# Kernel tuning notes

Measured on AMD Instinct MI355X. Metric: run time of the kernel, lower is better.

Reference implementation:

```python
import math
import jax
import jax.numpy as jnp
from jax import lax

D_MODEL = 1024
BATCH = 2
SEQ = 16384
DEPTH = 2

GRID_W = 64
CTX_LEN = 256
N_MOD = 9
D_FF = 2816
RMS_EPS = 1e-6
LN_EPS = 1e-5
F32 = jnp.float32
NEG_INF = -1e30

GLA_HEADS = 4
GLA_DK = 32
GLA_DV = 64
GLA_RANK = 16
GLA_GATE_TAU = 16.0
GLA_CHUNK = 64

NA_HEADS = 4
NA_DIM = 64
NA_ROWS = 8
NA_COLS = 16

DIFF_HEADS = 4
DIFF_DK = 32
DIFF_DV = 64
Q_BLOCK = 128
ROPE_BASE = 10000.0

CONV_CH = 256
CONV_K = 31

D_MIX = GLA_HEADS * GLA_DV + NA_HEADS * NA_DIM + DIFF_HEADS * DIFF_DV + CONV_CH
PROJ_SIZES = (GLA_HEADS * GLA_DK, GLA_HEADS * GLA_DK, GLA_HEADS * GLA_DV, GLA_HEADS * GLA_DV, GLA_RANK, GLA_RANK,
              NA_HEADS * NA_DIM, NA_HEADS * NA_DIM, NA_HEADS * NA_DIM,
              DIFF_HEADS * 2 * DIFF_DK, DIFF_HEADS * 2 * DIFF_DK, DIFF_HEADS * DIFF_DV,
              2 * CONV_CH)
D_PROJ = sum(PROJ_SIZES)


def rms_norm(x, w):
    xf = x.astype(F32)
    y = xf * lax.rsqrt(jnp.mean(xf * xf, axis=-1, keepdims=True) + RMS_EPS)
    return (y * w.astype(F32)).astype(x.dtype)


def layer_norm(x, g, b):
    xf = x.astype(F32)
    mu = jnp.mean(xf, axis=-1, keepdims=True)
    xc = xf - mu
    var = jnp.mean(xc * xc, axis=-1, keepdims=True)
    return (xc * lax.rsqrt(var + LN_EPS) * g.astype(F32) + b.astype(F32)).astype(x.dtype)


def modulate(x, shift, scale):
    return x * (1.0 + scale) + shift


def swiglu(h, w13, w2):
    a, u = jnp.split(h @ w13, 2, axis=-1)
    return (jax.nn.silu(a) * u) @ w2


def split_projection(z):
    offsets, acc = [], 0
    for s in PROJ_SIZES[:-1]:
        acc += s
        offsets.append(acc)
    return jnp.split(z, offsets, axis=-1)


def axial_rope_tables(seq, dim):
    t = jnp.arange(seq)
    row = (t // GRID_W).astype(F32)
    col = (t % GRID_W).astype(F32)
    half = dim // 2
    inv = 1.0 / (ROPE_BASE ** (jnp.arange(0, half, 2, dtype=F32) / half))
    ang_r = row[:, None] * inv
    ang_c = col[:, None] * inv
    ang = jnp.concatenate([ang_r, ang_r, ang_c, ang_c], axis=-1)
    return jnp.cos(ang), jnp.sin(ang)


def apply_rope(x, cos, sin):
    half = x.shape[-1] // 2

    def rot(u):
        u1, u2 = jnp.split(u, 2, axis=-1)
        return jnp.concatenate([-u2, u1], axis=-1)

    rotated = jnp.concatenate([rot(x[..., :half]), rot(x[..., half:])], axis=-1)
    cos = cos[None, :, None, :].astype(x.dtype)
    sin = sin[None, :, None, :].astype(x.dtype)
    return x * cos + rotated * sin


def softmax_attention(q, k, v):
    s = jnp.einsum('bqhd,bkhd->bhqk', q, k).astype(F32) * (q.shape[-1] ** -0.5)
    p = jax.nn.softmax(s, axis=-1).astype(v.dtype)
    return jnp.einsum('bhqk,bkhd->bqhd', p, v)


def gla_chunked(q, k, v, lg, s0):
    b_, l_, h_, dk = q.shape
    dv = v.shape[-1]
    n = l_ // GLA_CHUNK
    q, k, lg = [t.reshape(b_, n, GLA_CHUNK, h_, dk) for t in (q, k, lg)]
    v = v.reshape(b_, n, GLA_CHUNK, h_, dv)
    bcum = jnp.cumsum(lg, axis=2)
    blast = bcum[:, :, -1]
    q_in = q * jnp.exp(bcum)
    k_in = k * jnp.exp(-bcum)
    causal = jnp.tril(jnp.ones((GLA_CHUNK, GLA_CHUNK), dtype=bool))
    a = jnp.where(causal, jnp.einsum('bnihd,bnjhd->bnhij', q_in, k_in), 0.0)
    o_intra = jnp.einsum('bnhij,bnjhv->bnihv', a, v)
    k_out = k * jnp.exp(blast[:, :, None] - bcum)
    u = jnp.einsum('bnjhd,bnjhv->bnhdv', k_out, v)
    decay = jnp.exp(blast)

    def step(s, inp):
        dc, uc = inp
        return dc[..., None] * s + uc, s

    s_fin, s_prev = lax.scan(step, s0, (jnp.moveaxis(decay, 1, 0), jnp.moveaxis(u, 1, 0)))
    s_prev = jnp.moveaxis(s_prev, 0, 1)
    o_inter = jnp.einsum('bnihd,bnhdv->bnihv', q_in, s_prev)
    return (o_intra + o_inter).reshape(b_, l_, h_, dv), s_fin


def gla_final_state(k, v, lg):
    bcum = jnp.cumsum(lg, axis=1)
    kk = k * jnp.exp(bcum[:, -1:] - bcum)
    return jnp.einsum('blhd,blhv->bhdv', kk, v)


def gla_output(o, g, norm_w):
    b_, l_ = o.shape[:2]
    return rms_norm(o, norm_w).reshape(b_, l_, GLA_HEADS * GLA_DV) * jax.nn.silu(g)


def gla_group(px, pc, wa_f, ba_f, wa_b, ba_b, norm_w, ctx_out):
    def prep(p):
        q, k, v, g, a_f, a_b = p
        b_, l_ = q.shape[:2]
        q = q.reshape(b_, l_, GLA_HEADS, GLA_DK) * (GLA_DK ** -0.5)
        k = k.reshape(b_, l_, GLA_HEADS, GLA_DK)
        v = v.reshape(b_, l_, GLA_HEADS, GLA_DV)
        lg_f = (jax.nn.log_sigmoid(a_f @ wa_f + ba_f) / GLA_GATE_TAU).reshape(b_, l_, GLA_HEADS, GLA_DK)
        lg_b = (jax.nn.log_sigmoid(a_b @ wa_b + ba_b) / GLA_GATE_TAU).reshape(b_, l_, GLA_HEADS, GLA_DK)
        return q, k, v, g, lg_f, lg_b

    def flip(t):
        return jnp.flip(t, axis=1)

    qx, kx, vx, gx, fx, bx = prep(px)
    qc, kc, vc, gc, fc, bc = prep(pc)
    if ctx_out:
        zero = jnp.zeros((qc.shape[0], GLA_HEADS, GLA_DK, GLA_DV), qc.dtype)
        oc_f, sc_f = gla_chunked(qc, kc, vc, fc, zero)
        oc_b, sc_b = gla_chunked(flip(qc), flip(kc), flip(vc), flip(bc), zero)
        oc = gla_output(oc_f + flip(oc_b), gc, norm_w)
    else:
        sc_f = gla_final_state(kc, vc, fc)
        sc_b = gla_final_state(flip(kc), flip(vc), flip(bc))
        oc = None
    ox_f, _ = gla_chunked(qx, kx, vx, fx, sc_f)
    ox_b, _ = gla_chunked(flip(qx), flip(kx), flip(vx), flip(bx), sc_b)
    return gla_output(ox_f + flip(ox_b), gx, norm_w), oc


def neighborhood_attention(q, k, v, kc, vc, rpb, rows):
    b_, l_, h_, d = q.shape
    wr = min(NA_ROWS, rows)
    r = jnp.arange(rows)
    row_start = jnp.clip(r - wr // 2, 0, rows - wr)
    row_idx = row_start[:, None] + jnp.arange(wr)
    qg = q.reshape(b_, rows, GRID_W, h_, d) * (d ** -0.5)
    kg = k.reshape(b_, rows, GRID_W, h_, d)[:, row_idx]
    vg = v.reshape(b_, rows, GRID_W, h_, d)[:, row_idx]
    col = jnp.arange(GRID_W)
    col_start = jnp.clip(col - NA_COLS // 2, 0, GRID_W - NA_COLS)
    in_win = (col[None, :] >= col_start[:, None]) & (col[None, :] < col_start[:, None] + NA_COLS)
    row_off = row_idx - r[:, None] + (NA_ROWS - 1)
    col_off = jnp.clip(col[None, :] - col[:, None] + (NA_COLS - 1), 0, 2 * NA_COLS - 2)
    bias = rpb[:, row_off][..., col_off]
    bias = jnp.transpose(bias, (1, 0, 3, 2, 4)).astype(F32)
    s_win = jnp.einsum('brqhd,brikhd->brhqik', qg, kg).astype(F32) + bias
    s_win = jnp.where(in_win[:, None, :], s_win, NEG_INF)
    s_ctx = jnp.einsum('brqhd,bchd->brhqc', qg, kc).astype(F32)
    nwin = wr * GRID_W
    s = jnp.concatenate([s_win.reshape(b_, rows, h_, GRID_W, nwin), s_ctx], axis=-1)
    p = jax.nn.softmax(s, axis=-1).astype(v.dtype)
    p_win = p[..., :nwin].reshape(b_, rows, h_, GRID_W, wr, GRID_W)
    out = (jnp.einsum('brhqik,brikhd->brqhd', p_win, vg)
           + jnp.einsum('brhqc,bchd->brqhd', p[..., nwin:], vc))
    return out.reshape(b_, l_, h_ * d)


def na_group(px, pc, rpb, rows, ctx_out):
    def heads(p):
        b_, l_ = p[0].shape[:2]
        return [t.reshape(b_, l_, NA_HEADS, NA_DIM) for t in p]

    q, k, v = heads(px)
    qc, kc, vc = heads(pc)
    ox = neighborhood_attention(q, k, v, kc, vc, rpb, rows)
    if not ctx_out:
        return ox, None
    oc = softmax_attention(qc, kc, vc)
    return ox, oc.reshape(oc.shape[0], oc.shape[1], NA_HEADS * NA_DIM)


def diff_softmax_pair(q1, q2, k1, k2, v, lam):
    scale = DIFF_DK ** -0.5
    s1 = jnp.einsum('bqhd,bkhd->bhqk', q1, k1).astype(F32) * scale
    s2 = jnp.einsum('bqhd,bkhd->bhqk', q2, k2).astype(F32) * scale
    p = jax.nn.softmax(s1, axis=-1) - lam * jax.nn.softmax(s2, axis=-1)
    return jnp.einsum('bhqk,bkhd->bqhd', p.astype(v.dtype), v)


def diff_output(o, norm_w, lambda_init):
    b_, l_ = o.shape[:2]
    return (rms_norm(o, norm_w) * (1.0 - lambda_init)).reshape(b_, l_, DIFF_HEADS * DIFF_DV)


def diff_group(px, pc, lq1, lk1, lq2, lk2, norm_w, lambda_init, cos, sin, ctx_out):
    def heads(p):
        q, k, v = p
        b_, l_ = q.shape[:2]
        q = q.reshape(b_, l_, DIFF_HEADS, 2, DIFF_DK)
        k = k.reshape(b_, l_, DIFF_HEADS, 2, DIFF_DK)
        return q[..., 0, :], q[..., 1, :], k[..., 0, :], k[..., 1, :], v.reshape(b_, l_, DIFF_HEADS, DIFF_DV)

    q1, q2, k1, k2, v = heads(px)
    q1, q2, k1, k2 = [apply_rope(t, cos, sin) for t in (q1, q2, k1, k2)]
    q1c, q2c, k1c, k2c, vc = heads(pc)
    lam = (jnp.exp(jnp.sum(lq1.astype(F32) * lk1.astype(F32)))
           - jnp.exp(jnp.sum(lq2.astype(F32) * lk2.astype(F32))) + lambda_init)
    k1a = jnp.concatenate([k1c, k1], axis=1)
    k2a = jnp.concatenate([k2c, k2], axis=1)
    va = jnp.concatenate([vc, v], axis=1)
    b_, l_ = q1.shape[:2]
    nb = l_ // Q_BLOCK

    def blocks(t):
        return jnp.swapaxes(t.reshape(b_, nb, Q_BLOCK, DIFF_HEADS, DIFF_DK), 0, 1)

    o = lax.map(lambda qs: diff_softmax_pair(qs[0], qs[1], k1a, k2a, va, lam), (blocks(q1), blocks(q2)))
    o = jnp.swapaxes(o, 0, 1).reshape(b_, l_, DIFF_HEADS, DIFF_DV)
    ox = diff_output(o, norm_w, lambda_init)
    if not ctx_out:
        return ox, None
    return ox, diff_output(diff_softmax_pair(q1c, q2c, k1c, k2c, vc, lam), norm_w, lambda_init)


def conformer_conv(z, dw, dw_b, ln_g, ln_b, pw, pw_b):
    a, gte = jnp.split(z, 2, axis=-1)
    u = a * jax.nn.sigmoid(gte)
    u = lax.conv_general_dilated(u, dw[:, None, :], window_strides=(1,),
                                 padding=[(CONV_K // 2, CONV_K // 2)],
                                 dimension_numbers=('NWC', 'WIO', 'NWC'),
                                 feature_group_count=CONV_CH) + dw_b
# ... rest of the reference not shown
```

## Files before the change

kernel.hip:

```cpp
#include <hip/hip_runtime.h>
#include <hip/hip_cooperative_groups.h>
#include <cstdio>
#include <cstdint>
namespace cg = cooperative_groups;
#define MK_PER_PHASE 0
namespace pg8 {
#define PG8_LAS __attribute__((address_space(3)))
typedef unsigned short bf16_t;
typedef short bf16x8 __attribute__((ext_vector_type(8)));
typedef float f32x4 __attribute__((ext_vector_type(4)));
typedef unsigned u32x4 __attribute__((ext_vector_type(4)));
constexpr int BM = 256, BK = 64, HALF = 128, HTB = HALF * BK * 2  , STAGE_BYTES = 8 * HTB, NXCD = 8, WGM = 8;

__host__ __device__ __forceinline__ int lds_byte(int r, int c) { const int st = (r >> 4) * 2 + (c >> 5), rr = r & 15, cc = c & 31, ob = rr * 64 + cc * 2; return st * 1024 + (ob ^ (((ob >> 9) & 1) << 5)); }
__host__ __device__ __forceinline__ void stage_rc(int b, int& R, int& C) { const int st = b / 1024, sb = b % 1024, swz = sb ^ (((sb >> 9) & 1) << 5); R = (st >> 1) * 16 + swz / 64; C = (st & 1) * 32 + (swz % 64) / 2; }
__host__ __device__ __forceinline__ int perm32(int rho) { const int n = rho >> 4, i = rho & 15; return 8 * (i >> 2) + 4 * n + (i & 3); }

struct Unit { int pm, pn; };
struct Gemm { const bf16_t* A; const bf16_t* Bt; int M, N, K; };

struct StaticOrder {
    int nM, nN, nwg, G, c;
    __host__ __device__ void init(int M, int N, int G_, int c_) { nM = M / BM; nN = N / BM; nwg = nM * nN; G = G_; c = c_; }
    __host__ __device__ bool next(int i, Unit& u) const {
// ... 176 lines not shown
        for (int ai = 0; ai < 2; ++ai)
#pragma unroll
            for (int m = 0; m < 4; ++m) {
                u16* rowp = O + (size_t)(row0 + ai * 128 + m * 16) * DFF + col0;
                const f32x4 a0 = acc[ai][0][m][0], a1 = acc[ai][0][m][1], u0 = acc[ai][1][m][0], u1 = acc[ai][1][m][1];
                float h[8];
#pragma unroll
                for (int e = 0; e < 4; ++e) { h[e] = silu_f(a0[e]) * u0[e]; h[4 + e] = silu_f(a1[e]) * u1[e]; }
                u32x4 w; w.x = pg8::cvt_pk_bf16(h[0], h[1]); w.y = pg8::cvt_pk_bf16(h[2], h[3]); w.z = pg8::cvt_pk_bf16(h[4], h[5]); w.w = pg8::cvt_pk_bf16(h[6], h[7]);
                *(u32x4*)rowp = w;
            }
    }
};
struct EpiResid {
    static constexpr bool PERM = false, AFTER_DRAIN = false;
    float* hx; float* hc; const float* gate0;
    float coef;
    __device__ __forceinline__ void operator()(const f32x4 (&acc)[2][2][4][2], const pg8::Unit& u, int wr, int wc, int fr, int fq) const {
        const int g = u.pm < 64 ? 0 : (u.pm < 128 ? 1 : 2);
        float* base = (u.pm < 128) ? (hx + (size_t)u.pm * 256 * D) : (hc + (size_t)(u.pm - 128) * 256 * D);
        const int row0 = wr * 64 + fr, col0 = u.pn * 256 + wc * 32 + 4 * fq;
        const float* gate = gate0 + (size_t)g * 9 * D;
        f32x4 gv[2][2];
#pragma unroll
        for (int bj = 0; bj < 2; ++bj)
#pragma unroll
            for (int n = 0; n < 2; ++n) gv[bj][n] = *(const f32x4*)(gate + col0 + bj * 128 + n * 16) * coef;
#pragma unroll
        for (int ai = 0; ai < 2; ++ai)
#pragma unroll
            for (int m = 0; m < 4; ++m) {
                float* rowp = base + (size_t)(row0 + ai * 128 + m * 16) * D + col0;
#pragma unroll
                for (int bj = 0; bj < 2; ++bj)
#pragma unroll
                    for (int n = 0; n < 2; ++n) { f32x4* p = (f32x4*)(rowp + bj * 128 + n * 16); *p = *p + gv[bj][n] * acc[ai][bj][m][n]; }
            }
    }
};
struct EpiProj {
    static constexpr bool PERM = true, AFTER_DRAIN = false;
    u16* O;
    __device__ __forceinline__ void operator()(const f32x4 (&acc)[2][2][4][2], const pg8::Unit& u, int wr, int wc, int fr, int fq) const {
        const int row0 = u.pm * 256 + wr * 64 + fr, col0 = u.pn * 256 + wc * 32 + 8 * fq;
#pragma unroll
        for (int ai = 0; ai < 2; ++ai)
#pragma unroll
            for (int m = 0; m < 4; ++m) {
                u16* rowp = O + (size_t)(row0 + ai * 128 + m * 16) * DPROJ;
#pragma unroll
                for (int bj = 0; bj < 2; ++bj) {
// ... 90 lines not shown
                transpose_item(a.in[I_WIN] + (size_t)l * D * DPROJ, DPROJ, (u16*)(a.ws + WS_WIN) + (size_t)l * NPROJ * D, D, kb * 64, nb * 32, nb * 32, scr, lane); continue; }
            r -= 2 * IIN;
            if (r < 2 * IOUT) { const int l = r / IOUT; r -= l * IOUT; const int kb = r / 32, nb = r % 32;
                transpose_item(a.in[I_WOUT] + (size_t)l * D * D, D, (u16*)(a.ws + WS_WOUT) + (size_t)l * D * D, D, kb * 64, nb * 32, nb * 32, scr, lane); continue; }
            r -= 2 * IOUT;
            { const int l = r / IPW; r -= l * IPW; const int kb = r / 8, nb = r % 8;
                transpose_item(a.in[I_CPW] + (size_t)l * 256 * 256, 256, (u16*)(a.ws + WS_PWT) + (size_t)l * 256 * 256, 256, kb * 64, nb * 32, nb * 32, scr, lane); }
        }
    }
}

__device__ __forceinline__ void phase_norm(const Args& a, int layer, int which, int M, bool first) {
    int tid = threadIdx.x; asm volatile("" : "+v"(tid)); const int lane = tid & 63, wave = tid >> 6;
    const float* nw = a.in[which == 0 ? I_NF1 : (which == 1 ? I_NMIX : I_NF2)] + (size_t)layer * D;
    u16* A = (u16*)(a.ws + WS_A);
    for (int row = blockIdx.x * 8 + wave; row < M; row += gridDim.x * 8) {
        const float* src = first ? ((row < MX) ? a.in[I_X] + (size_t)row * D : a.in[I_CTX] + (size_t)(row - MX) * D) : hrow(a, row);
        const int g = row < SEQ ? 0 : (row < MX ? 1 : 2);
        const float* sh = modp(a, layer, g, 3 * which), * scl = modp(a, layer, g, 3 * which + 1);
        f32x4 v[4]; float ss = 0.f;
#pragma unroll
        for (int j = 0; j < 4; ++j) { v[j] = ((const f32x4*)src)[lane + 64 * j]; ss += (v[j].x * v[j].x + v[j].y * v[j].y) + (v[j].z * v[j].z + v[j].w * v[j].w); }
        if (first) { f32x4* hd = (f32x4*)hrow(a, row);
#pragma unroll
            for (int j = 0; j < 4; ++j) hd[lane + 64 * j] = v[j]; }
        const float rstd = rsqrtf(wave_sum(ss) * (1.0f / D) + 1e-6f);
        u32x2* o = (u32x2*)(A + (size_t)row * D);
#pragma unroll
        for (int j = 0; j < 4; ++j) {
            const f32x4 w4 = ((const f32x4*)nw)[lane + 64 * j], s4 = ((const f32x4*)scl)[lane + 64 * j], b4 = ((const f32x4*)sh)[lane + 64 * j];
            const f32x4 y = (v[j] * rstd) * w4 * (s4 + 1.0f) + b4;
            u32x2 p; p.x = pk2(y.x, y.y); p.y = pk2(y.z, y.w); o[lane + 64 * j] = p;
        }
    }
}
__device__ __forceinline__ void phase_final(const Args& a) {
    int tid = threadIdx.x; asm volatile("" : "+v"(tid)); const int lane = tid & 63, wave = tid >> 6;
    const float* nw = a.in[I_FNORM];
    for (int row = blockIdx.x * 8 + wave; row < MX; row += gridDim.x * 8) {
        f32x4* p = (f32x4*)(a.out + (size_t)row * D);
        f32x4 v[4]; float ss = 0.f;
#pragma unroll
        for (int j = 0; j < 4; ++j) { v[j] = p[lane + 64 * j]; ss += (v[j].x * v[j].x + v[j].y * v[j].y) + (v[j].z * v[j].z + v[j].w * v[j].w); }
        const float rstd = rsqrtf(wave_sum(ss) * (1.0f / D) + 1e-6f);
#pragma unroll
        for (int j = 0; j < 4; ++j) p[lane + 64 * j] = (v[j] * rstd) * ((const f32x4*)nw)[lane + 64 * j];
    }
}

__device__ __forceinline__ void prep_unit(const Args& a, int layer, int unit, uchar* lds) {
    int tid = threadIdx.x; asm volatile("" : "+v"(tid)); const int b = unit / NCH, c = unit % NCH;
    u16* P = (u16*)(a.ws + WS_X);
    unsigned* ctl = (unsigned*)(a.ws + WS_CTL) + layer * 64;
    unsigned* lmax = (unsigned*)lds;
    u16* T = (u16*)(lds + 256);
    if (tid < 12) lmax[tid] = 0u;
    __syncthreads();
    const float* tr = (const float*)(a.ws + WS_MISC);
    {
        const int tk = tid >> 3, row = row_of(b, c, tk);
        const int t = (c - 4) * 64 + tk, gr = t >> 6, gc = t & 63;
#pragma unroll
        for (int e = 0; e < 2; ++e) {
            const int id = (tid & 7) * 2 + e, isk = id >> 3, h = (id >> 1) & 3, s = id & 1;
            u16* p = P + (size_t)row * DPROJ + C_DQ + isk * 256 + h * 64 + s * 32;
            bf16x8 raw[4];
#pragma unroll
            for (int q = 0; q < 4; ++q) raw[q] = ((const bf16x8*)p)[q];
            float x[32];
#pragma unroll
            for (int q = 0; q < 4; ++q)
#pragma unroll
                for (int i = 0; i < 8; ++i) x[q * 8 + i] = bf2f((u16)raw[q][i]);
            if (c >= 4) {
#pragma unroll
                for (int j = 0; j < 8; ++j) {
                    const float cr = tr[(gr * 8 + j) * 2], sr = tr[(gr * 8 + j) * 2 + 1], cc = tr[4096 + (gc * 8 + j) * 2], sc = tr[4096 + (gc * 8 + j) * 2 + 1];
                    const float x0 = x[j], x1 = x[j + 8], y0 = x[16 + j], y1 = x[24 + j];
                    x[j] = x0 * cr - x1 * sr; x[j + 8] = x1 * cr + x0 * sr;
                    x[16 + j] = y0 * cc - y1 * sc; x[24 + j] = y1 * cc + y0 * sc;
                }
                u32x4 o[4];
#pragma unroll
// ... 35 lines not shown
            for (int q = 0; q < 4; ++q) {
                u32x4 o; unsigned w[4];
#pragma unroll
                for (int i = 0; i < 4; ++i) { const int t0 = hf * 32 + q * 8 + i * 2; w[i] = (unsigned)T[t0 * 264 + r] | ((unsigned)T[(t0 + 1) * 264 + r] << 16); }
                o.x = w[0]; o.y = w[1]; o.z = w[2]; o.w = w[3];
                ((u32x4*)dst)[q] = o;
            }
        }
    }
    __syncthreads();
    if (tid < 8) atomicMax(&ctl[(b * 4 + (tid >> 1)) * 2 + (tid & 1)], lmax[tid]);
    else if (tid < 12) atomicMax(&ctl[16 + b * 4 + (tid - 8)], lmax[tid]);
    __syncthreads();
}

template <int dir> __device__ __forceinline__ void gla_bcum(const Args& a, int layer, const u16* prow, int h, int lane, float (&bc)[32]) {
    const float* wa = a.in[dir ? I_WAB : I_WAF] + (size_t)layer * 16 * 128 + h * 32;
    const float* ba = a.in[dir ? I_BAB : I_BAF] + (size_t)layer * 128 + h * 32;
    const bf16x8 r0 = *(const bf16x8*)(prow + C_AF + dir * 16), r1 = *(const bf16x8*)(prow + C_AF + dir * 16 + 8);
    float av[16];
#pragma unroll
    for (int i = 0; i < 8; ++i) { av[i] = bf2f((u16)r0[i]); av[8 + i] = bf2f((u16)r1[i]); }
#pragma unroll
    for (int d = 0; d < 32; ++d) {
        float z = ba[d];
#pragma unroll
        for (int r = 0; r < 16; ++r) z += av[r] * wa[r * 128 + d];
        const float ls = fminf(z, 0.f) - __logf(1.0f + __expf(-fabsf(z)));
        bc[d] = ls * (1.0f / 16.0f);
        if ((d & 3) == 3) __builtin_amdgcn_sched_barrier(0);
    }
#pragma unroll
    for (int off = 1; off < 64; off <<= 1) {
#pragma unroll
// ... 1 lines not shown
            if (dir == 0) { const float t = __shfl_up(bc[d], off); if (lane >= off) bc[d] += t; }
            else { const float t = __shfl_down(bc[d], off); if (lane + off < 64) bc[d] += t; }
        }
    }
}
__device__ __forceinline__ int gla_scan_idx(int dir, int c) { return dir == 0 ? c : ((c < 4) ? 3 - c : 263 - c); }

template <int dir> __device__ __forceinline__ void gla_g1_wave(const Args& a, int layer, int b, int c, int h, uchar* wlds, int lane) {
    asm volatile("" : "+v"(lane));
    const int fr = lane & 15, fq = lane >> 4;
    const u16* P = (const u16*)(a.ws + WS_X);
    const u16* prow = P + (size_t)row_of(b, c, lane) * DPROJ;
    u16* VT = (u16*)wlds;
    u16* KT = (u16*)(wlds + 8192);
    float* U = (float*)(a.ws + WS_U); float* DEC = (float*)(a.ws + WS_DEC);
    {
        bf16x8 vr[8];
#pragma unroll
        for (int q = 0; q < 8; ++q) vr[q] = ((const bf16x8*)(prow + C_GV + h * 64))[q];
#pragma unroll
        for (int q = 0; q < 8; ++q)
#pragma unroll
            for (int i = 0; i < 8; ++i) VT[(q * 8 + i) * 64 + lane] = (u16)vr[q][i];
    }
    float bc[32];
    gla_bcum<dir>(a, layer, prow, h, lane, bc);
    const int n = gla_scan_idx(dir, c);
    const size_t sidx = ((size_t)((b * 2 + dir) * 4 + h) * NCH + n);
    {
        f32x4* bcp = (f32x4*)((float*)(a.ws + WS_BC) + ((((size_t)((b * 2 + dir) * 4 + h) * NCH + c) * 64 + lane) * 32));
#pragma unroll
        for (int q = 0; q < 8; ++q) bcp[q] = (f32x4){bc[q * 4], bc[q * 4 + 1], bc[q * 4 + 2], bc[q * 4 + 3]};
    }
    {
        bf16x8 kr[4];
#pragma unroll
        for (int q = 0; q < 4; ++q) kr[q] = ((const bf16x8*)(prow + C_GK + h * 32))[q];
#pragma unroll
        for (int d = 0; d < 32; ++d) { const float bl = __shfl(bc[d], dir ? 0 : 63); KT[d * 64 + lane] = f2bf(bf2f((u16)kr[d >> 3][d & 7]) * __expf(bl - bc[d])); }
    }
    if (lane == (dir ? 0 : 63)) {
#pragma unroll
        for (int q = 0; q < 8; ++q) { f32x4 o;
#pragma unroll
            for (int e = 0; e < 4; ++e) o[e] = __expf(bc[q * 4 + e]);
            ((f32x4*)(DEC + sidx * 32))[q] = o; }
    }
    WAVE_SYNC();
    f32x4 acc[4][2];
#pragma unroll
    for (int dvb = 0; dvb < 4; ++dvb)
#pragma unroll
// ... 58 lines not shown
#pragma unroll
        for (int q = 0; q < 8; ++q)
#pragma unroll
            for (int i = 0; i < 8; ++i) VT[(q * 8 + i) * 64 + lane] = (u16)vr[q][i];
    }
    f32x4 O[4][4];
#pragma unroll
    for (int qb = 0; qb < 4; ++qb)
#pragma unroll
        for (int dvb = 0; dvb < 4; ++dvb) O[qb][dvb] = (f32x4){0.f, 0.f, 0.f, 0.f};
#pragma unroll
    for (int dir = 0; dir < 2; ++dir) {
        __builtin_amdgcn_sched_barrier(0);
        const int n = gla_scan_idx(dir, c);
        const float* sp = U + ((size_t)((b * 2 + dir) * 4 + h) * NCH + n) * 2048;
        u32x4 qpk[4], kpk[4];
        {
            const f32x4* bcp = (const f32x4*)((const float*)(a.ws + WS_BC) + ((((size_t)((b * 2 + dir) * 4 + h) * NCH + c) * 64 + lane) * 32));
#pragma unroll
            for (int q = 0; q < 4; ++q) {
                const bf16x8 qr = ((const bf16x8*)(prow + C_GQ + h * 32))[q], kr = ((const bf16x8*)(prow + C_GK + h * 32))[q];
                const f32x4 b0 = bcp[2 * q], b1 = bcp[2 * q + 1];
                float e[8];
#pragma unroll
                for (int i = 0; i < 4; ++i) { e[i] = __expf(b0[i]); e[4 + i] = __expf(b1[i]); }
                unsigned wq[4], wk[4];
#pragma unroll
                for (int i = 0; i < 4; ++i) {
                    wq[i] = pk2(bf2f((u16)qr[2 * i]) * 0.17677669529663687f * e[2 * i], bf2f((u16)qr[2 * i + 1]) * 0.17677669529663687f * e[2 * i + 1]);
                    wk[i] = pk2(bf2f((u16)kr[2 * i]) * __builtin_amdgcn_rcpf(e[2 * i]), bf2f((u16)kr[2 * i + 1]) * __builtin_amdgcn_rcpf(e[2 * i + 1]));
                }
                qpk[q] = (u32x4){wq[0], wq[1], wq[2], wq[3]}; kpk[q] = (u32x4){wk[0], wk[1], wk[2], wk[3]};
            }
        }
        WAVE_SYNC();
#pragma unroll
        for (int q = 0; q < 4; ++q) ((u32x4*)(R0 + lane * 32))[q] = qpk[q];
#pragma unroll
        for (int q = 0; q < 4; ++q) { u32x4 o; unsigned w[4];
#pragma unroll
            for (int i = 0; i < 4; ++i) { const int d = q * 8 + 2 * i; w[i] = pk2(sp[d * 64 + lane], sp[(d + 1) * 64 + lane]); }
            o.x = w[0]; o.y = w[1]; o.z = w[2]; o.w = w[3]; ((u32x4*)(ST + lane * 32))[q] = o; }
        WAVE_SYNC();
        bf16x8 qf[4];
#pragma unroll
        for (int qb = 0; qb < 4; ++qb) qf[qb] = *(const bf16x8*)(R0 + (qb * 16 + fr) * 32 + fq * 8);
        WAVE_SYNC();
#pragma unroll
        for (int q = 0; q < 4; ++q) ((u32x4*)(R0 + lane * 32))[q] = kpk[q];
        WAVE_SYNC();
#pragma unroll
        for (int dvb = 0; dvb < 4; ++dvb) {
            const bf16x8 sf = *(const bf16x8*)(ST + (dvb * 16 + fr) * 32 + fq * 8);
#pragma unroll
            for (int qb = 0; qb < 4; ++qb) O[qb][dvb] = __builtin_amdgcn_mfma_f32_16x16x32_bf16(sf, qf[qb], O[qb][dvb], 0, 0, 0);
        }
#pragma unroll
// ... 50 lines not shown
            *(u32x2*)(MIX + (size_t)row * D + h * 64 + v0) = w;
        }
    }
    WAVE_SYNC();
}

__device__ __forceinline__ void conv_unit(const Args& a, int layer, int unit, uchar* lds, const bf16x8 (&wf)[2][8]) {
    int tid = threadIdx.x; asm volatile("" : "+v"(tid)); const int lane = tid & 63, wave = tid >> 6, fr = lane & 15, fq = lane >> 4;
    int t0, L, rowbase;
    if (unit < 1024) { const int b = unit >> 9; t0 = (unit & 511) * 32; L = SEQ; rowbase = b * SEQ; }
    else { const int uu = unit - 1024, b = uu >> 3; t0 = (uu & 7) * 32; L = CTXL; rowbase = MX + b * CTXL; }
    const u16* P = (const u16*)(a.ws + WS_X);
    float* Ub = (float*)lds;
    float* Y = (float*)(lds + 65536);
    u16* Z = (u16*)(lds + 98304);
    for (int i = tid; i < 62 * 64; i += 512) {
        const int p = i >> 6, c4 = (i & 63) * 4, t = t0 - 15 + p;
        f32x4 u = (f32x4){0.f, 0.f, 0.f, 0.f};
        if (t >= 0 && t < L) {
            const u16* pr = P + (size_t)(rowbase + t) * DPROJ;
            const s16x4 av = *(const s16x4*)(pr + C_CA + c4), gv = *(const s16x4*)(pr + C_CG + c4);
#pragma unroll
            for (int e = 0; e < 4; ++e) { const float g = bf2f((u16)gv[e]); u[e] = bf2f((u16)av[e]) / (1.0f + __expf(-g)); }
        }
        *(f32x4*)(Ub + p * 256 + c4) = u;
    }
    __syncthreads();
    {
        const int c = tid & 255, th = tid >> 8;
        const float* dw = a.in[I_CDW] + (size_t)layer * 31 * 256 + c;
        float w[31];
#pragma unroll
        for (int k = 0; k < 31; ++k) w[k] = dw[k * 256];
        const float bias = a.in[I_CDWB][layer * 256 + c];
        float uw[46];
#pragma unroll
        for (int i = 0; i < 46; ++i) uw[i] = Ub[(th * 16 + i) * 256 + c];
#pragma unroll
        for (int tt = 0; tt < 16; ++tt) {
            float acc = bias;
// ... 321 lines not shown
    }
}


template <int QH> __device__ __forceinline__ void na_unit(const Args& a, int layer, int b, int h, int g, uchar* lds) {
    int tid = threadIdx.x; asm volatile("" : "+v"(tid)); const int lane = tid & 63, wave = __builtin_amdgcn_readfirstlane(tid >> 6), fr = lane & 15, fq = lane >> 4;
    const u16* P = (const u16*)(a.ws + WS_X);
    const u16* VTN = (const u16*)(a.ws + WS_VTN) + (size_t)(b * 4 + h) * 64 * NKEY;
    u16* Ks = (u16*)lds;
    u16* Vs = (u16*)(lds + 2 * 64 * 64 * 2);
    const int r = 8 * g + wave, rsw = min(max(r - 4, 0), 248);
    const float C2 = 0.125f * LOG2E;
    const float km = __uint_as_float(((const unsigned*)(a.ws + WS_CTL))[layer * 64 + 16 + b * 4 + h]);
    const float bmax = ((const float*)(a.ws + WS_MISC))[8192 + layer];
    const float* rpb = a.in[I_RPB] + (size_t)(layer * 4 + h) * 15 * 31;
    bf16x8 qf[2][2]; float negb[2], ls[2];
    unsigned mlo = 0u;
#pragma unroll
    for (int qq = 0; qq < 2; ++qq) {
        const int qblk = 2 * QH + qq;
        const int qrow = b * SEQ + r * 64 + qblk * 16 + fr; float n2 = 0.f;
#pragma unroll
        for (int ks = 0; ks < 2; ++ks) qf[qq][ks] = load_scaled8(P + (size_t)qrow * DPROJ + C_NQ + h * 64 + ks * 32 + fq * 8, C2, n2);
        n2 += __shfl_xor(n2, 16); n2 += __shfl_xor(n2, 32);
        negb[qq] = -(sqrtf(n2 * km) + bmax * LOG2E); ls[qq] = 0.f;
        const int c = qblk * 16 + fr, cs = min(max(c - 8, 0), 48);
#pragma unroll
        for (int kb = 0; kb < 4; ++kb)
#pragma unroll
            for (int j = 0; j < 4; ++j) { const int kc = kb * 16 + fq * 4 + j; const unsigned bit = (kc >= cs && kc < cs + 16) ? 1u : 0u; const int idx = (qq * 4 + kb) * 4 + j;
                mlo |= bit << idx; }
    }
    f32x4 O[2][4];
#pragma unroll
    for (int qq = 0; qq < 2; ++qq)
#pragma unroll
        for (int dvb = 0; dvb < 4; ++dvb) O[qq][dvb] = (f32x4){0.f, 0.f, 0.f, 0.f};
    const int lo = min(max(8 * g - 4, 0), 248), hi = min(max(8 * g + 3, 0), 248) + 7, nwin = hi - lo + 1, ntiles = nwin + 4;
    const int sr = tid >> 3, pc = tid & 7;
    auto kaddr = [&](int t) -> const u16* { const int krow = (t < nwin) ? (b * SEQ + (lo + t) * 64 + sr) : (MX + b * CTXL + (t - nwin) * 64 + sr); return P + (size_t)krow * DPROJ + C_NK + h * 64 + pc * 8; };
    auto vaddr = [&](int t) -> const u16* { const int key0 = (t < nwin) ? (CTXL + (lo + t) * 64) : ((t - nwin) * 64); return VTN + (size_t)sr * NKEY + key0 + pc * 8; };
    bf16x8 kreg = *(const bf16x8*)kaddr(0), vreg = *(const bf16x8*)vaddr(0);
    __syncthreads();
#pragma unroll 1
    for (int t = 0; t < ntiles; ++t) {
        u16* Kb = Ks + (t & 1) * 64 * 64; u16* Vb = Vs + (t & 1) * 64 * 72;
        *(bf16x8*)(Kb + sr * 64 + ((pc ^ ((sr >> 1) & 7)) * 8)) = kreg; *(bf16x8*)(Vb + sr * 72 + pc * 8) = vreg;
        __syncthreads();
        if (t + 1 < ntiles) { kreg = *(const bf16x8*)kaddr(t + 1); vreg = *(const bf16x8*)vaddr(t + 1); }
        const bool win = t < nwin; const int kr = lo + t;
        if (win && (kr < rsw || kr > rsw + 7)) continue;
        float bl[3][4];
        if (win) {
#pragma unroll
            for (int dl = 0; dl < 3; ++dl)
#pragma unroll
                for (int j = 0; j < 4; ++j) { const int co = min(max(16 * (dl - 1) + fq * 4 + j - fr + 15, 0), 30); bl[dl][j] = rpb[(kr - r + 7) * 31 + co] * LOG2E; }
        }
#pragma unroll
        for (int i = 0; i < 2; ++i) {
            bf16x8 kf[2][2], vf[4];
#pragma unroll
            for (int kbb = 0; kbb < 2; ++kbb)
#pragma unroll
                for (int ks = 0; ks < 2; ++ks) kf[kbb][ks] = *(const bf16x8*)(Kb + ((2 * i + kbb) * 16 + fr) * 64 + (((ks * 4 + fq) ^ (fr >> 1)) * 8));
#pragma unroll
            for (int dvb = 0; dvb < 4; ++dvb) { const u16* vp = Vb + (dvb * 16 + fr) * 72 + (2 * i) * 16 + fq * 4;
                const s16x4 vlo = *(const s16x4*)vp, vhi = *(const s16x4*)(vp + 16); vf[dvb] = __builtin_shufflevector(vlo, vhi, 0, 1, 2, 3, 4, 5, 6, 7); }
#pragma unroll
            for (int qq = 0; qq < 2; ++qq) {
                const int qblk = 2 * QH + qq;
                if (win && ((qblk == 0 && i == 1) || (qblk == 3 && i == 0))) continue;
// ... 26 lines not shown
    u16* MIX = (u16*)(a.ws + WS_A);
#pragma unroll
    for (int qq = 0; qq < 2; ++qq) {
        const int qblk = 2 * QH + qq;
        float l = ls[qq]; l += __shfl_xor(l, 16); l += __shfl_xor(l, 32);
        const float il = 1.0f / l; const int qrow = b * SEQ + r * 64 + qblk * 16 + fr;
#pragma unroll
        for (int dvb = 0; dvb < 4; ++dvb) {
            u32x2 w; w.x = pk2(O[qq][dvb][0] * il, O[qq][dvb][1] * il); w.y = pk2(O[qq][dvb][2] * il, O[qq][dvb][3] * il);
            *(u32x2*)(MIX + (size_t)qrow * D + 256 + h * 64 + dvb * 16 + fq * 4) = w;
        }
    }
}


__device__ __forceinline__ void ctx_resid_gemm(const Args& a, const u16* A, const u16* Bt, int K, const float* gate, float coef, uchar* lds) {
    int tid = threadIdx.x; asm volatile("" : "+v"(tid)); const int lane = tid & 63, wave = __builtin_amdgcn_readfirstlane(tid >> 6), fr = lane & 15, fq = lane >> 4;
    float* red = (float*)lds;
    float* Hc = (float*)(a.ws + WS_HC);
    const int nks = K >> 5;
    for (int tile = blockIdx.x; tile < 256; tile += gridDim.x) {
        const int row0 = (tile >> 4) * 32, col0 = (tile & 15) * 64;
        f32x4 acc[2][4];
#pragma unroll
        for (int rb = 0; rb < 2; ++rb)
#pragma unroll
            for (int cb = 0; cb < 4; ++cb) acc[rb][cb] = (f32x4){0.f, 0.f, 0.f, 0.f};
#pragma unroll 4
        for (int ks = wave; ks < nks; ks += 8) {
            bf16x8 af[2], bfr[4];
#pragma unroll
// ... 5 lines not shown
#pragma unroll
                for (int cb = 0; cb < 4; ++cb) acc[rb][cb] = __builtin_amdgcn_mfma_f32_16x16x32_bf16(bfr[cb], af[rb], acc[rb][cb], 0, 0, 0);
        }
        __syncthreads();
#pragma unroll
        for (int rb = 0; rb < 2; ++rb)
#pragma unroll
            for (int cb = 0; cb < 4; ++cb) *(f32x4*)(red + wave * 2048 + (rb * 16 + fr) * 64 + cb * 16 + fq * 4) = acc[rb][cb];
        __syncthreads();
        {
            const int idx = tid * 4, rr = idx >> 6, cc = idx & 63;
            f32x4 sum = (f32x4){0.f, 0.f, 0.f, 0.f};
#pragma unroll
            for (int w = 0; w < 8; ++w) sum = sum + *(const f32x4*)(red + w * 2048 + idx);
            const f32x4 gv = *(const f32x4*)(gate + col0 + cc) * coef;
            f32x4* p = (f32x4*)(Hc + (size_t)(row0 + rr) * D + col0 + cc);
            *p = *p + gv * sum;
        }
    }
    __syncthreads();
}


#ifndef PROBE_DIFF
#define PROBE_DIFF 1
#endif
#ifndef PROBE_NA
#define PROBE_NA 1
#endif
#ifndef PROBE_G13
#define PROBE_G13 1
#endif
// ... 28 lines not shown
        if constexpr (sp == 0) { if constexpr ((PHMASK & 2) != 0) for (int rep = 0; rep < PROBE_NORM; ++rep) phase_norm(a, layer, 0, MT, layer == 0); }
        if constexpr (sp == 3) { if constexpr ((PHMASK & 2) != 0) for (int rep = 0; rep < PROBE_NORM; ++rep) phase_norm(a, layer, 1, MT, false); }
        if constexpr (sp == 9) { if constexpr ((PHMASK & 2) != 0) for (int rep = 0; rep < PROBE_NORM; ++rep) phase_norm(a, layer, 2, Mpost, false); }
        if constexpr ((sp == 1 || sp == 10) && (PHMASK & 4)) {
            const int M = (sp == 1) ? MT : Mpost;
            pg8::Gemm g{Abuf, (const u16*)(a.ws + WS_W13) + (size_t)(layer * 2 + (sp == 1 ? 0 : 1)) * 2 * DFF * D, M, 2 * DFF, D};
            pg8::StaticOrder S; S.init(M, 2 * DFF, G, bid);
            EpiSwiglu E{Xbuf};
            for (int rep = 0; rep < PROBE_G13; ++rep) pg8::gemm_phase<EpiSwiglu, pg8::StaticOrder, true, true>((LAS unsigned char*)lds, g, S, E);
        }
        if constexpr ((sp == 2 || sp == 11) && (PHMASK & 4)) {
            constexpr bool with_ctx = (sp == 2) || !last;
            const u16* W2t = (const u16*)(a.ws + WS_W2) + (size_t)(layer * 2 + (sp == 2 ? 0 : 1)) * D * DFF;
            pg8::Gemm g{Xbuf, W2t, MX, D, DFF};
            pg8::StaticOrder S; S.init(MX, D, G, bid);
            EpiResid E{a.out, (float*)(a.ws + WS_HC), modp(a, layer, 0, sp == 2 ? 2 : 8), 0.5f};
            pg8::gemm_phase<EpiResid, pg8::StaticOrder, true, true>((LAS unsigned char*)lds, g, S, E);
            if constexpr (with_ctx) ctx_resid_gemm(a, Xbuf + (size_t)MX * DFF, W2t, DFF, modp(a, layer, 2, sp == 2 ? 2 : 8), 0.5f, lds);
        }
        if constexpr (sp == 4 && (PHMASK & 4)) {
            pg8::Gemm g{Abuf, (const u16*)(a.ws + WS_WIN) + (size_t)layer * NPROJ * D, MT, NPROJ, D};
            pg8::StaticOrder S; S.init(MT, NPROJ, G, bid);
            EpiProj E{Xbuf};
            pg8::gemm_phase<EpiProj, pg8::StaticOrder, true, true>((LAS unsigned char*)lds, g, S, E);
        }
        if constexpr (sp == 5) {
            if constexpr ((PHMASK & 8) != 0) for (int u = bid; u < 2 * NCH; u += G) prep_unit(a, layer, u, lds);
            __syncthreads();
            if constexpr ((PHMASK & 16) != 0) for (int rep = 0; rep < PROBE_G1; ++rep) {
                const int gw = bid * 8 + wave, NGW = G * 8;
                for (int wu = gw; wu < 4096; wu += NGW) {
                    const int dir = wu & 1, h = (wu >> 1) & 3, xc = (wu >> 3) & 255, b = wu >> 11;
                    if (dir) gla_g1_wave<1>(a, layer, b, xc + 4, h, lds + wave * 16384, lane); else gla_g1_wave<0>(a, layer, b, xc + 4, h, lds + wave * 16384, lane);
// ... 18 lines not shown
        if constexpr (sp == 6) {
            if constexpr ((PHMASK & 64) != 0) gla_scan(a, lds);
            if constexpr ((PHMASK & 128) != 0) for (int rep = 0; rep < PROBE_NA; ++rep) for (int u = bid; u < 512; u += G) { const int uu = u >> 1; if (u & 1) na_unit<1>(a, layer, uu >> 7, (uu >> 5) & 3, uu & 31, lds); else na_unit<0>(a, layer, uu >> 7, (uu >> 5) & 3, uu & 31, lds); }
            if constexpr ((PHMASK & 128) != 0 && !last) for (int wu = bid * 8 + wave; wu < 2 * 4 * 16; wu += G * 8) na_wave(a, layer, true, wu, lane);
            if constexpr ((PHMASK & 256) != 0) for (int rep = 0; rep < PROBE_DIFF; ++rep) for (int u = bid; u < 512; u += G) { const int b = u >> 8, h = (u >> 6) & 3, qb = u & 63; diff_unit(a, layer, b, h, b * SEQ + qb * 256, NCH, lds); }
            if constexpr ((PHMASK & 256) != 0 && !last) for (int u = bid; u < 8; u += G) { const int b = u >> 2, h = u & 3; diff_unit(a, layer, b, h, MX + b * CTXL, 4, lds); }
        }
        if constexpr (sp == 7) {
            __syncthreads();
            if constexpr ((PHMASK & 512) != 0) for (int rep = 0; rep < PROBE_G3; ++rep) for (int wu = bid * 8 + wave; wu < 2 * NCH * 4; wu += G * 8) { const int c = (wu >> 2) % NCH; if (last && c < 4) continue; gla_g3_wave(a, layer, wu, lds + wave * 16384, lane); }
        }
        if constexpr (sp == 8 && (PHMASK & 4)) {
            const u16* Wot = (const u16*)(a.ws + WS_WOUT) + (size_t)layer * D * D;
            pg8::Gemm g{Abuf, Wot, MX, D, D};
            pg8::StaticOrder S; S.init(MX, D, G, bid);
            EpiResid E{a.out, (float*)(a.ws + WS_HC), modp(a, layer, 0, 5), 1.0f};
            pg8::gemm_phase<EpiResid, pg8::StaticOrder, true, true>((LAS unsigned char*)lds, g, S, E);
            if constexpr (!last) ctx_resid_gemm(a, Abuf + (size_t)MX * D, Wot, D, modp(a, layer, 2, 5), 1.0f, lds);
        }
    }
}
template <int PHMASK, int PH> __device__ __forceinline__ void run_phase(const Args& a, int lo, int hi, unsigned char* lds, cg::grid_group& grid, const XcdBarrier& bar) {
    if (lo <= PH && PH < hi) { if (PH > lo) { if (PH == lo + 1) grid.sync(); else xcd_barrier(bar); } phase_body<PHMASK, PH>(a, lds); }
}
template <int PHMASK> __device__ __forceinline__ void run_phases(const Args& a, unsigned char* lds) {
    cg::grid_group grid = cg::this_grid();
    const int lo = a.ph_lo, hi = a.ph_hi;
    volatile LAS unsigned* st = (volatile LAS unsigned*)((LAS unsigned char*)lds + 131072);
    if (threadIdx.x < 2) st[threadIdx.x] = 0u;
    __syncthreads();
    const XcdBarrier bar = xcd_barrier_post((unsigned*)(a.ws + WS_CTL) + 16384, st);
#define RP(k) run_phase<PHMASK, k>(a, lo, hi, lds, grid, bar);
    RP(0) RP(1) RP(2) RP(3) RP(4) RP(5) RP(6) RP(7) RP(8) RP(9) RP(10) RP(11) RP(12) RP(13) RP(14) RP(15) RP(16) RP(17) RP(18) RP(19) RP(20) RP(21) RP(22) RP(23) RP(24) RP(25)
// ... 56 lines not shown
```

Before: 5.811 ms.

## Batch norm rows, hoist loads across GLA/conv/NA paths, read residual from inputs

Residual GEMM epilogues now take a separate source pointer, so the first layer reads x/ctx directly instead of needing a copy into the residual buffer. The norm and final-norm phases process four rows per wave to overlap loads and amortise weight fetches. Several GLA, conv and diff-attention routines issue global loads earlier to hide latency, and the NA relative-position bias is staged in LDS with LOG2E pre-applied. Together these target memory latency and redundant traffic, at the cost of higher register pressure.

After: 5.689 ms. -2.1%, faster.

```diff
diff --git a/kernel.hip b/kernel.hip
--- a/kernel.hip
+++ b/kernel.hip
@@ -214,11 +214,12 @@
 };
 struct EpiResid {
     static constexpr bool PERM = false, AFTER_DRAIN = false;
-    float* hx; float* hc; const float* gate0;
+    float* hx; float* hc; const float* sx; const float* sc; const float* gate0;
     float coef;
     __device__ __forceinline__ void operator()(const f32x4 (&acc)[2][2][4][2], const pg8::Unit& u, int wr, int wc, int fr, int fq) const {
         const int g = u.pm < 64 ? 0 : (u.pm < 128 ? 1 : 2);
         float* base = (u.pm < 128) ? (hx + (size_t)u.pm * 256 * D) : (hc + (size_t)(u.pm - 128) * 256 * D);
+        const float* sbase = (u.pm < 128) ? (sx + (size_t)u.pm * 256 * D) : (sc + (size_t)(u.pm - 128) * 256 * D);
         const int row0 = wr * 64 + fr, col0 = u.pn * 256 + wc * 32 + 4 * fq;
         const float* gate = gate0 + (size_t)g * 9 * D;
         f32x4 gv[2][2];
@@ -230,11 +231,11 @@
         for (int ai = 0; ai < 2; ++ai)
 #pragma unroll
             for (int m = 0; m < 4; ++m) {
-                float* rowp = base + (size_t)(row0 + ai * 128 + m * 16) * D + col0;
+                float* rowp = base + (size_t)(row0 + ai * 128 + m * 16) * D + col0; const float* srcp = sbase + (size_t)(row0 + ai * 128 + m * 16) * D + col0;
 #pragma unroll
                 for (int bj = 0; bj < 2; ++bj)
 #pragma unroll
-                    for (int n = 0; n < 2; ++n) { f32x4* p = (f32x4*)(rowp + bj * 128 + n * 16); *p = *p + gv[bj][n] * acc[ai][bj][m][n]; }
+                    for (int n = 0; n < 2; ++n) { const int off = bj * 128 + n * 16; *(f32x4*)(rowp + off) = *(const f32x4*)(srcp + off) + gv[bj][n] * acc[ai][bj][m][n]; }
             }
     }
 };
@@ -355,37 +356,51 @@
     int tid = threadIdx.x; asm volatile("" : "+v"(tid)); const int lane = tid & 63, wave = tid >> 6;
     const float* nw = a.in[which == 0 ? I_NF1 : (which == 1 ? I_NMIX : I_NF2)] + (size_t)layer * D;
     u16* A = (u16*)(a.ws + WS_A);
-    for (int row = blockIdx.x * 8 + wave; row < M; row += gridDim.x * 8) {
-        const float* src = first ? ((row < MX) ? a.in[I_X] + (size_t)row * D : a.in[I_CTX] + (size_t)(row - MX) * D) : hrow(a, row);
-        const int g = row < SEQ ? 0 : (row < MX ? 1 : 2);
+    constexpr int R = 4;
+    for (int row0 = (blockIdx.x * 8 + wave) * R; row0 < M; row0 += gridDim.x * 8 * R) {
+        const int g = row0 < SEQ ? 0 : (row0 < MX ? 1 : 2);
         const float* sh = modp(a, layer, g, 3 * which), * scl = modp(a, layer, g, 3 * which + 1);
-        f32x4 v[4]; float ss = 0.f;
-#pragma unroll
-        for (int j = 0; j < 4; ++j) { v[j] = ((const f32x4*)src)[lane + 64 * j]; ss += (v[j].x * v[j].x + v[j].y * v[j].y) + (v[j].z * v[j].z + v[j].w * v[j].w); }
-        if (first) { f32x4* hd = (f32x4*)hrow(a, row);
-#pragma unroll
-            for (int j = 0; j < 4; ++j) hd[lane + 64 * j] = v[j]; }
-        const float rstd = rsqrtf(wave_sum(ss) * (1.0f / D) + 1e-6f);
-        u32x2* o = (u32x2*)(A + (size_t)row * D);
-#pragma unroll
-        for (int j = 0; j < 4; ++j) {
-            const f32x4 w4 = ((const f32x4*)nw)[lane + 64 * j], s4 = ((const f32x4*)scl)[lane + 64 * j], b4 = ((const f32x4*)sh)[lane + 64 * j];
-            const f32x4 y = (v[j] * rstd) * w4 * (s4 + 1.0f) + b4;
-            u32x2 p; p.x = pk2(y.x, y.y); p.y = pk2(y.z, y.w); o[lane + 64 * j] = p;
+        f32x4 v[R][4];
+#pragma unroll
+        for (int q = 0; q < R; ++q) { const int row = row0 + q;
+            const float* src = first ? ((row < MX) ? a.in[I_X] + (size_t)row * D : a.in[I_CTX] + (size_t)(row - MX) * D) : hrow(a, row);
+#pragma unroll
+            for (int j = 0; j < 4; ++j) v[q][j] = ((const f32x4*)src)[lane + 64 * j]; }
+        f32x4 c4[4], b4[4];
+#pragma unroll
+        for (int j = 0; j < 4; ++j) { c4[j] = ((const f32x4*)nw)[lane + 64 * j] * (((const f32x4*)scl)[lane + 64 * j] + 1.0f); b4[j] = ((const f32x4*)sh)[lane + 64 * j]; }
+#pragma unroll
+        for (int q = 0; q < R; ++q) {
+            float ss = 0.f;
+#pragma unroll
+            for (int j = 0; j < 4; ++j) ss += (v[q][j].x * v[q][j].x + v[q][j].y * v[q][j].y) + (v[q][j].z * v[q][j].z + v[q][j].w * v[q][j].w);
+            const float rstd = rsqrtf(wave_sum(ss) * (1.0f / D) + 1e-6f);
+            u32x2* o = (u32x2*)(A + (size_t)(row0 + q) * D);
+#pragma unroll
+            for (int j = 0; j < 4; ++j) { const f32x4 y = (v[q][j] * rstd) * c4[j] + b4[j]; u32x2 p; p.x = pk2(y.x, y.y); p.y = pk2(y.z, y.w); o[lane + 64 * j] = p; }
         }
     }
 }
 __device__ __forceinline__ void phase_final(const Args& a) {
     int tid = threadIdx.x; asm volatile("" : "+v"(tid)); const int lane = tid & 63, wave = tid >> 6;
     const float* nw = a.in[I_FNORM];
-    for (int row = blockIdx.x * 8 + wave; row < MX; row += gridDim.x * 8) {
-        f32x4* p = (f32x4*)(a.out + (size_t)row * D);
-        f32x4 v[4]; float ss = 0.f;
-#pragma unroll
-        for (int j = 0; j < 4; ++j) { v[j] = p[lane + 64 * j]; ss += (v[j].x * v[j].x + v[j].y * v[j].y) + (v[j].z * v[j].z + v[j].w * v[j].w); }
-        const float rstd = rsqrtf(wave_sum(ss) * (1.0f / D) + 1e-6f);
-#pragma unroll
-        for (int j = 0; j < 4; ++j) p[lane + 64 * j] = (v[j] * rstd) * ((const f32x4*)nw)[lane + 64 * j];
+    constexpr int R = 4;
+    for (int row0 = (blockIdx.x * 8 + wave) * R; row0 < MX; row0 += gridDim.x * 8 * R) {
+        f32x4 v[R][4];
+#pragma unroll
+        for (int q = 0; q < R; ++q)
+#pragma unroll
+            for (int j = 0; j < 4; ++j) v[q][j] = ((const f32x4*)(a.out + (size_t)(row0 + q) * D))[lane + 64 * j];
+#pragma unroll
+        for (int q = 0; q < R; ++q) {
+            float ss = 0.f;
+#pragma unroll
+            for (int j = 0; j < 4; ++j) ss += (v[q][j].x * v[q][j].x + v[q][j].y * v[q][j].y) + (v[q][j].z * v[q][j].z + v[q][j].w * v[q][j].w);
+            const float rstd = rsqrtf(wave_sum(ss) * (1.0f / D) + 1e-6f);
+            f32x4* p = (f32x4*)(a.out + (size_t)(row0 + q) * D);
+#pragma unroll
+            for (int j = 0; j < 4; ++j) p[lane + 64 * j] = (v[q][j] * rstd) * ((const f32x4*)nw)[lane + 64 * j];
+        }
     }
 }
 
@@ -401,13 +416,21 @@
     {
         const int tk = tid >> 3, row = row_of(b, c, tk);
         const int t = (c - 4) * 64 + tk, gr = t >> 6, gc = t & 63;
+        bf16x8 raw2[2][4];
+#pragma unroll
+        for (int e = 0; e < 2; ++e) {
+            const int id = (tid & 7) * 2 + e, isk = id >> 3, h = (id >> 1) & 3, s = id & 1;
+            const u16* p = P + (size_t)row * DPROJ + C_DQ + isk * 256 + h * 64 + s * 32;
+#pragma unroll
+            for (int q = 0; q < 4; ++q) raw2[e][q] = ((const bf16x8*)p)[q];
+        }
 #pragma unroll
         for (int e = 0; e < 2; ++e) {
             const int id = (tid & 7) * 2 + e, isk = id >> 3, h = (id >> 1) & 3, s = id & 1;
             u16* p = P + (size_t)row * DPROJ + C_DQ + isk * 256 + h * 64 + s * 32;
             bf16x8 raw[4];
 #pragma unroll
-            for (int q = 0; q < 4; ++q) raw[q] = ((const bf16x8*)p)[q];
+            for (int q = 0; q < 4; ++q) raw[q] = raw2[e][q];
             float x[32];
 #pragma unroll
             for (int q = 0; q < 4; ++q)
@@ -473,10 +496,9 @@
     __syncthreads();
 }
 
-template <int dir> __device__ __forceinline__ void gla_bcum(const Args& a, int layer, const u16* prow, int h, int lane, float (&bc)[32]) {
+template <int dir> __device__ __forceinline__ void gla_bcum(const Args& a, int layer, const bf16x8 r0, const bf16x8 r1, int h, int lane, float (&bc)[32]) {
     const float* wa = a.in[dir ? I_WAB : I_WAF] + (size_t)layer * 16 * 128 + h * 32;
     const float* ba = a.in[dir ? I_BAB : I_BAF] + (size_t)layer * 128 + h * 32;
-    const bf16x8 r0 = *(const bf16x8*)(prow + C_AF + dir * 16), r1 = *(const bf16x8*)(prow + C_AF + dir * 16 + 8);
     float av[16];
 #pragma unroll
     for (int i = 0; i < 8; ++i) { av[i] = bf2f((u16)r0[i]); av[8 + i] = bf2f((u16)r1[i]); }
@@ -508,17 +530,21 @@
     u16* VT = (u16*)wlds;
     u16* KT = (u16*)(wlds + 8192);
     float* U = (float*)(a.ws + WS_U); float* DEC = (float*)(a.ws + WS_DEC);
+    bf16x8 kr[4];
+    const bf16x8 ar0 = *(const bf16x8*)(prow + C_AF + dir * 16), ar1 = *(const bf16x8*)(prow + C_AF + dir * 16 + 8);
     {
         bf16x8 vr[8];
 #pragma unroll
         for (int q = 0; q < 8; ++q) vr[q] = ((const bf16x8*)(prow + C_GV + h * 64))[q];
 #pragma unroll
+        for (int q = 0; q < 4; ++q) kr[q] = ((const bf16x8*)(prow + C_GK + h * 32))[q];
+#pragma unroll
         for (int q = 0; q < 8; ++q)
 #pragma unroll
             for (int i = 0; i < 8; ++i) VT[(q * 8 + i) * 64 + lane] = (u16)vr[q][i];
     }
     float bc[32];
-    gla_bcum<dir>(a, layer, prow, h, lane, bc);
+    gla_bcum<dir>(a, layer, ar0, ar1, h, lane, bc);
     const int n = gla_scan_idx(dir, c);
     const size_t sidx = ((size_t)((b * 2 + dir) * 4 + h) * NCH + n);
     {
@@ -527,9 +553,6 @@
         for (int q = 0; q < 8; ++q) bcp[q] = (f32x4){bc[q * 4], bc[q * 4 + 1], bc[q * 4 + 2], bc[q * 4 + 3]};
     }
     {
-        bf16x8 kr[4];
-#pragma unroll
-        for (int q = 0; q < 4; ++q) kr[q] = ((const bf16x8*)(prow + C_GK + h * 32))[q];
 #pragma unroll
         for (int d = 0; d < 32; ++d) { const float bl = __shfl(bc[d], dir ? 0 : 63); KT[d * 64 + lane] = f2bf(bf2f((u16)kr[d >> 3][d & 7]) * __expf(bl - bc[d])); }
     }
@@ -618,7 +641,14 @@
         __builtin_amdgcn_sched_barrier(0);
         const int n = gla_scan_idx(dir, c);
         const float* sp = U + ((size_t)((b * 2 + dir) * 4 + h) * NCH + n) * 2048;
-        u32x4 qpk[4], kpk[4];
+        u32x4 qpk[4], kpk[4], spk[4];
+        {
+#pragma unroll
+            for (int q = 0; q < 4; ++q) { unsigned w[4];
+#pragma unroll
+                for (int i = 0; i < 4; ++i) { const int d = q * 8 + 2 * i; w[i] = pk2(sp[d * 64 + lane], sp[(d + 1) * 64 + lane]); }
+                spk[q] = (u32x4){w[0], w[1], w[2], w[3]}; }
+        }
         {
             const f32x4* bcp = (const f32x4*)((const float*)(a.ws + WS_BC) + ((((size_t)((b * 2 + dir) * 4 + h) * NCH + c) * 64 + lane) * 32));
 #pragma unroll
@@ -641,10 +671,7 @@
 #pragma unroll
         for (int q = 0; q < 4; ++q) ((u32x4*)(R0 + lane * 32))[q] = qpk[q];
 #pragma unroll
-        for (int q = 0; q < 4; ++q) { u32x4 o; unsigned w[4];
-#pragma unroll
-            for (int i = 0; i < 4; ++i) { const int d = q * 8 + 2 * i; w[i] = pk2(sp[d * 64 + lane], sp[(d + 1) * 64 + lane]); }
-            o.x = w[0]; o.y = w[1]; o.z = w[2]; o.w = w[3]; ((u32x4*)(ST + lane * 32))[q] = o; }
+        for (int q = 0; q < 4; ++q) ((u32x4*)(ST + lane * 32))[q] = spk[q];
         WAVE_SYNC();
         bf16x8 qf[4];
 #pragma unroll
@@ -725,16 +752,22 @@
     float* Ub = (float*)lds;
     float* Y = (float*)(lds + 65536);
     u16* Z = (u16*)(lds + 98304);
-    for (int i = tid; i < 62 * 64; i += 512) {
-        const int p = i >> 6, c4 = (i & 63) * 4, t = t0 - 15 + p;
-        f32x4 u = (f32x4){0.f, 0.f, 0.f, 0.f};
-        if (t >= 0 && t < L) {
-            const u16* pr = P + (size_t)(rowbase + t) * DPROJ;
-            const s16x4 av = *(const s16x4*)(pr + C_CA + c4), gv = *(const s16x4*)(pr + C_CG + c4);
-#pragma unroll
-            for (int e = 0; e < 4; ++e) { const float g = bf2f((u16)gv[e]); u[e] = bf2f((u16)av[e]) / (1.0f + __expf(-g)); }
-        }
-        *(f32x4*)(Ub + p * 256 + c4) = u;
+    {
+        s16x4 av[8], gv[8];
+#pragma unroll
+        for (int it = 0; it < 8; ++it) {
+            const int i = tid + it * 512, p = i >> 6, c4 = (i & 63) * 4, t = t0 - 15 + p;
+            av[it] = (s16x4){0, 0, 0, 0}; gv[it] = av[it];
+            if (i < 62 * 64 && t >= 0 && t < L) { const u16* pr = P + (size_t)(rowbase + t) * DPROJ; av[it] = *(const s16x4*)(pr + C_CA + c4); gv[it] = *(const s16x4*)(pr + C_CG + c4); }
+        }
+#pragma unroll
+        for (int it = 0; it < 8; ++it) {
+            const int i = tid + it * 512, p = i >> 6, c4 = (i & 63) * 4;
+            f32x4 u;
+#pragma unroll
+            for (int e = 0; e < 4; ++e) { const float g = bf2f((u16)gv[it][e]); u[e] = bf2f((u16)av[it][e]) * __builtin_amdgcn_rcpf(1.0f + __expf(-g)); }
+            if (i < 62 * 64) *(f32x4*)(Ub + p * 256 + c4) = u;
+        }
     }
     __syncthreads();
     {
@@ -1086,6 +1119,7 @@
     const float km = __uint_as_float(((const unsigned*)(a.ws + WS_CTL))[layer * 64 + 16 + b * 4 + h]);
     const float bmax = ((const float*)(a.ws + WS_MISC))[8192 + layer];
     const float* rpb = a.in[I_RPB] + (size_t)(layer * 4 + h) * 15 * 31;
+    float* rpbs = (float*)(lds + 36864);
     bf16x8 qf[2][2]; float negb[2], ls[2];
     unsigned mlo = 0u;
 #pragma unroll
@@ -1114,6 +1148,7 @@
     auto vaddr = [&](int t) -> const u16* { const int key0 = (t < nwin) ? (CTXL + (lo + t) * 64) : ((t - nwin) * 64); return VTN + (size_t)sr * NKEY + key0 + pc * 8; };
     bf16x8 kreg = *(const bf16x8*)kaddr(0), vreg = *(const bf16x8*)vaddr(0);
     __syncthreads();
+    if (tid < 15 * 31) rpbs[tid] = rpb[tid] * LOG2E;
 #pragma unroll 1
     for (int t = 0; t < ntiles; ++t) {
         u16* Kb = Ks + (t & 1) * 64 * 64; u16* Vb = Vs + (t & 1) * 64 * 72;
@@ -1127,7 +1162,7 @@
 #pragma unroll
             for (int dl = 0; dl < 3; ++dl)
 #pragma unroll
-                for (int j = 0; j < 4; ++j) { const int co = min(max(16 * (dl - 1) + fq * 4 + j - fr + 15, 0), 30); bl[dl][j] = rpb[(kr - r + 7) * 31 + co] * LOG2E; }
+                for (int j = 0; j < 4; ++j) { const int co = min(max(16 * (dl - 1) + fq * 4 + j - fr + 15, 0), 30); bl[dl][j] = rpbs[(kr - r + 7) * 31 + co]; }
         }
 #pragma unroll
         for (int i = 0; i < 2; ++i) {
@@ -1184,7 +1219,7 @@
 }
 
 
-__device__ __forceinline__ void ctx_resid_gemm(const Args& a, const u16* A, const u16* Bt, int K, const float* gate, float coef, uchar* lds) {
+__device__ __forceinline__ void ctx_resid_gemm(const Args& a, const u16* A, const u16* Bt, int K, const float* gate, float coef, uchar* lds, const float* src) {
     int tid = threadIdx.x; asm volatile("" : "+v"(tid)); const int lane = tid & 63, wave = __builtin_amdgcn_readfirstlane(tid >> 6), fr = lane & 15, fq = lane >> 4;
     float* red = (float*)lds;
     float* Hc = (float*)(a.ws + WS_HC);
@@ -1220,8 +1255,8 @@
 #pragma unroll
             for (int w = 0; w < 8; ++w) sum = sum + *(const f32x4*)(red + w * 2048 + idx);
             const f32x4 gv = *(const f32x4*)(gate + col0 + cc) * coef;
-            f32x4* p = (f32x4*)(Hc + (size_t)(row0 + rr) * D + col0 + cc);
-            *p = *p + gv * sum;
+            const size_t off = (size_t)(row0 + rr) * D + col0 + cc;
+            *(f32x4*)(Hc + off) = *(const f32x4*)(src + off) + gv * sum;
         }
     }
     __syncthreads();
@@ -1280,9 +1315,12 @@
             const u16* W2t = (const u16*)(a.ws + WS_W2) + (size_t)(layer * 2 + (sp == 2 ? 0 : 1)) * D * DFF;
             pg8::Gemm g{Xbuf, W2t, MX, D, DFF};
             pg8::StaticOrder S; S.init(MX, D, G, bid);
-            EpiResid E{a.out, (float*)(a.ws + WS_HC), modp(a, layer, 0, sp == 2 ? 2 : 8), 0.5f};
+            constexpr bool from_inputs = (sp == 2 && layer == 0);
+            float* const Hc = (float*)(a.ws + WS_HC);
+            const float* sx = from_inputs ? a.in[I_X] : (const float*)a.out; const float* sc = from_inputs ? a.in[I_CTX] : (const float*)Hc;
+            EpiResid E{a.out, Hc, sx, sc, modp(a, layer, 0, sp == 2 ? 2 : 8), 0.5f};
             pg8::gemm_phase<EpiResid, pg8::StaticOrder, true, true>((LAS unsigned char*)lds, g, S, E);
-            if constexpr (with_ctx) ctx_resid_gemm(a, Xbuf + (size_t)MX * DFF, W2t, DFF, modp(a, layer, 2, sp == 2 ? 2 : 8), 0.5f, lds);
+            if constexpr (with_ctx) ctx_resid_gemm(a, Xbuf + (size_t)MX * DFF, W2t, DFF, modp(a, layer, 2, sp == 2 ? 2 : 8), 0.5f, lds, sc);
         }
         if constexpr (sp == 4 && (PHMASK & 4)) {
             pg8::Gemm g{Abuf, (const u16*)(a.ws + WS_WIN) + (size_t)layer * NPROJ * D, MT, NPROJ, D};
@@ -1331,9 +1369,10 @@
             const u16* Wot = (const u16*)(a.ws + WS_WOUT) + (size_t)layer * D * D;
             pg8::Gemm g{Abuf, Wot, MX, D, D};
             pg8::StaticOrder S; S.init(MX, D, G, bid);
-            EpiResid E{a.out, (float*)(a.ws + WS_HC), modp(a, layer, 0, 5), 1.0f};
+            float* const Hc = (float*)(a.ws + WS_HC);
+            EpiResid E{a.out, Hc, (const float*)a.out, (const float*)Hc, modp(a, layer, 0, 5), 1.0f};
             pg8::gemm_phase<EpiResid, pg8::StaticOrder, true, true>((LAS unsigned char*)lds, g, S, E);
-            if constexpr (!last) ctx_resid_gemm(a, Abuf + (size_t)MX * D, Wot, D, modp(a, layer, 2, 5), 1.0f, lds);
+            if constexpr (!last) ctx_resid_gemm(a, Abuf + (size_t)MX * D, Wot, D, modp(a, layer, 2, 5), 1.0f, lds, (const float*)Hc);
         }
     }
 }
```
